# Optimization experiments

Hardware: AMD Instinct MI355X
Metric: run time of the kernel (lower is better)

## Reference

```python
"""Hybrid bidirectional encoder layer with Hymba-style parallel head groups.

Each layer: pre-RMSNorm -> ONE combined input projection whose columns are split among
(a) windowed grouped-query attention (|q-k| <= 128, per-head sink logit, QK-norm, T5
relative-position bias shared across layers) computed in banded 128-blocks, and
(b) chunked gMLP spatial gating (chunks of 128 positions, one full 128x128 position-mixing
matrix per channel group, bidirectional so unmasked). Each group output is RMS-normalised
with its own gain, the two are concatenated and sent through ONE output projection, then
added to the residual. A pre-RMSNorm SwiGLU FFN follows.

Inputs: x_prompt (BATCH, SEQ, D_MODEL), x_sample (DEC_BATCH, DEC_SEQ, D_MODEL), weights.
Outputs: (y_prompt (BATCH, SEQ, D_MODEL), y_sample (DEC_BATCH, DEC_SEQ, D_MODEL)).
"""
import math
import jax, jax.numpy as jnp
from jax import lax
import numpy as np

D_MODEL = 1024
BATCH = 4
SEQ = 4096
DEPTH = 1
DEC_BATCH = 8
DEC_SEQ = 4096

HEAD_DIM = 64
N_HEADS = 8
N_KV = 2
GROUP = N_HEADS // N_KV
ATT_WIDTH = N_HEADS * HEAD_DIM
KV_WIDTH = N_KV * HEAD_DIM
GM_HEADS = 8
GM_HD = 64
GM_WIDTH = GM_HEADS * GM_HD
MIX_WIDTH = ATT_WIDTH + GM_WIDTH
IN_WIDTH = ATT_WIDTH + 2 * KV_WIDTH + 2 * GM_WIDTH
BLK = 128
WINDOW = 128
CHUNK = 128
N_BUCKETS = 32
MAX_DIST = 128
D_FF = int(math.ceil(8 * D_MODEL / 3 / 256) * 256)
EPS = 1e-6
NEG = -1e30


def rms_norm(x, g):
    xf = x.astype(jnp.float32)
    y = xf * lax.rsqrt(jnp.mean(xf * xf, axis=-1, keepdims=True) + EPS)
    return (y * g.astype(jnp.float32)).astype(x.dtype)


def t5_buckets(rel):
    """Bidirectional T5 bucket of relative position rel = key_pos - query_pos (numpy int)."""
    half = N_BUCKETS // 2
    max_exact = half // 2
    ret = (rel > 0).astype(np.int32) * half
    n = np.abs(rel)
    large = max_exact + (np.log(np.maximum(n, 1).astype(np.float32) / max_exact)
                         / np.log(MAX_DIST / max_exact) * (half - max_exact)).astype(np.int32)
    large = np.minimum(large, half - 1)
    return (ret + np.where(n < max_exact, n, large)).astype(np.int32)


def windowed_gqa(q, k, v, q_gain, k_gain, sink, rel_table):
    B, S, _ = q.shape
    nb = S // BLK
    q = rms_norm(q.reshape(B, S, N_KV, GROUP, HEAD_DIM), q_gain)
    k = rms_norm(k.reshape(B, S, N_KV, HEAD_DIM), k_gain)
    v = v.reshape(B, S, N_KV, HEAD_DIM)
    pad = ((0, 0), (BLK, BLK), (0, 0), (0, 0))
    kp = jnp.pad(k, pad).reshape(B, nb + 2, BLK, N_KV, HEAD_DIM)
    vp = jnp.pad(v, pad).reshape(B, nb + 2, BLK, N_KV, HEAD_DIM)
    kband = jnp.concatenate([kp[:, :-2], kp[:, 1:-1], kp[:, 2:]], axis=2)
    vband = jnp.concatenate([vp[:, :-2], vp[:, 1:-1], vp[:, 2:]], axis=2)
    qb = q.reshape(B, nb, BLK, N_KV, GROUP, HEAD_DIM)
    scores = jnp.einsum("bnqkgd,bnskd->bnkgqs", qb, kband).astype(jnp.float32)
    scores = scores * (1.0 / math.sqrt(HEAD_DIM))
    rel = (np.arange(3 * BLK) - BLK)[None, :] - np.arange(BLK)[:, None]
    bias = rel_table.astype(jnp.float32)[t5_buckets(rel)]
    bias = jnp.transpose(bias, (2, 0, 1)).reshape(N_KV, GROUP, BLK, 3 * BLK)
    band = np.abs(rel) <= WINDOW
    key_pos = np.arange(nb)[:, None] * BLK - BLK + np.arange(3 * BLK)[None, :]
    valid = (key_pos >= 0) & (key_pos < S)
    mask = band[None] & valid[:, None, :]
    scores = jnp.where(mask[None, :, None, None], scores + bias[None, None], NEG)
    s_sink = sink.astype(jnp.float32).reshape(N_KV, GROUP)[None, None, :, :, None, None]
    m = jnp.maximum(jnp.max(scores, axis=-1, keepdims=True), s_sink)
    e = jnp.exp(scores - m)
    probs = e / (jnp.sum(e, axis=-1, keepdims=True) + jnp.exp(s_sink - m))
    out = jnp.einsum("bnkgqs,bnskd->bnqkgd", probs.astype(v.dtype), vband)
    return out.reshape(B, S, ATT_WIDTH)


def chunked_spatial_gating(u, v, v_gain, w_s, b_s):
    B, S, _ = u.shape
    nc = S // CHUNK
    u = jax.nn.gelu(u)
    v = rms_norm(jax.nn.gelu(v), v_gain)
    vh = v.reshape(B, nc, CHUNK, GM_HEADS, GM_HD)
    s = jnp.einsum("hpq,bcqhd->bcphd", w_s, vh) + jnp.transpose(b_s)[None, None, :, :, None]
    return (u.reshape(B, nc, CHUNK, GM_HEADS, GM_HD) * s).reshape(B, S, GM_WIDTH)


def encoder_layer(x, rel_table, norm1, w_in, q_gain, k_gain, sink, v_gain, w_s, b_s,
                  attn_out_gain, gmlp_out_gain, w_o, norm2, w_gate, w_up, w_down):
    h = rms_norm(x, norm1)
    proj = h @ w_in
    o1 = ATT_WIDTH
    o2 = o1 + KV_WIDTH
    o3 = o2 + KV_WIDTH
    o4 = o3 + GM_WIDTH
    q, k, v = proj[..., :o1], proj[..., o1:o2], proj[..., o2:o3]
    gu, gv = proj[..., o3:o4], proj[..., o4:]
    a = rms_norm(windowed_gqa(q, k, v, q_gain, k_gain, sink, rel_table), attn_out_gain)
    g = rms_norm(chunked_spatial_gating(gu, gv, v_gain, w_s, b_s), gmlp_out_gain)
    x = x + jnp.concatenate([a, g], axis=-1) @ w_o
    h2 = rms_norm(x, norm2)
    x = x + (jax.nn.silu(h2 @ w_gate) * (h2 @ w_up)) @ w_down
    return x


def setup_inputs(seed: int = 0) -> dict:
    key = jax.random.key(seed)
    ks = jax.random.split(key, 20)
    f = jnp.float32
    nrm = lambda k, shape, s: jax.random.normal(k, shape, f) * s
    L = DEPTH
    return {
        "x_prompt": nrm(ks[0], (BATCH, SEQ, D_MODEL), 1.0),
        "x_sample": nrm(ks[1], (DEC_BATCH, DEC_SEQ, D_MODEL), 1.0),
        "rel_bias_table": nrm(ks[2], (N_BUCKETS, N_HEADS), 0.5),
        "norm1": 1.0 + nrm(ks[3], (L, D_MODEL), 0.05),
        "w_in": nrm(ks[4], (L, D_MODEL, IN_WIDTH), D_MODEL ** -0.5),
        "q_gain": 1.0 + nrm(ks[5], (L, HEAD_DIM), 0.05),
        "k_gain": 1.0 + nrm(ks[6], (L, HEAD_DIM), 0.05),
        "sink": nrm(ks[7], (L, N_HEADS), 0.5),
        "v_gain": 1.0 + nrm(ks[8], (L, GM_WIDTH), 0.05),
        "w_s": nrm(ks[9], (L, GM_HEADS, CHUNK, CHUNK), CHUNK ** -0.5),
        "b_s": 1.0 + nrm(ks[10], (L, GM_HEADS, CHUNK), 0.1),
        "attn_out_gain": 1.0 + nrm(ks[11], (L, ATT_WIDTH), 0.05),
        "gmlp_out_gain": 1.0 + nrm(ks[12], (L, GM_WIDTH), 0.05),
        "w_o": nrm(ks[13], (L, MIX_WIDTH, D_MODEL), MIX_WIDTH ** -0.5),
        "norm2": 1.0 + nrm(ks[14], (L, D_MODEL), 0.05),
        "w_gate": nrm(ks[15], (L, D_MODEL, D_FF), D_MODEL ** -0.5),
        "w_up": nrm(ks[16], (L, D_MODEL, D_FF), D_MODEL ** -0.5),
        "w_down": nrm(ks[17], (L, D_FF, D_MODEL), D_FF ** -0.5),
    }


def reference(x_prompt, x_sample, rel_bias_table, norm1, w_in, q_gain, k_gain, sink, v_gain,
              w_s, b_s, attn_out_gain, gmlp_out_gain, w_o, norm2, w_gate, w_up, w_down):
    y_prompt = x_prompt
    y_sample = x_sample
    for l in range(DEPTH):
        params = (rel_bias_table, norm1[l], w_in[l], q_gain[l], k_gain[l], sink[l], v_gain[l],
                  w_s[l], b_s[l], attn_out_gain[l], gmlp_out_gain[l], w_o[l], norm2[l],
                  w_gate[l], w_up[l], w_down[l])
        y_prompt = encoder_layer(y_prompt, *params)
        y_sample = encoder_layer(y_sample, *params)
    return (y_prompt, y_sample)
```

## Files before the change

### kernel.hip

```cpp
#include <hip/hip_runtime.h>
#include <cstdio>
#include <cstdint>

typedef unsigned short bf16_t;
constexpr int D = 1024, SEQ = 4096, NSEQ = 12, M = NSEQ * SEQ, MP = 4 * SEQ;
constexpr int INW = 1792, DFF = 2816, NGU = 2 * DFF;
constexpr float EPS = 1e-6f, LOG2E = 1.4426950408889634f, QSCALE = 0.125f * LOG2E;

constexpr size_t MiB = 1u << 20;
constexpr size_t WS_CTL = 0;
constexpr size_t WS_WIN = 1 * MiB;
constexpr size_t WS_WO = 5 * MiB;
constexpr size_t WS_WGU = 7 * MiB;
constexpr size_t WS_WDN = 18 * MiB;
constexpr size_t WS_WS = 24 * MiB;
constexpr size_t WS_VSSQ = 25 * MiB;
constexpr size_t WS_SSQ2 = 27 * MiB;
constexpr size_t WS_XN = 32 * MiB;
constexpr size_t WS_PROJ = 128 * MiB;
constexpr size_t WS_H = 32 * MiB;
constexpr size_t WS_MIX = 296 * MiB;
constexpr size_t WS_X1B = 392 * MiB;
constexpr size_t WS_END = 488 * MiB;

__device__ __forceinline__ unsigned f2bf(float f) { unsigned u = __builtin_bit_cast(unsigned, f); return (u + 0x7fffu + ((u >> 16) & 1u)) >> 16; }
__device__ __forceinline__ float bf2f(bf16_t b) { return __builtin_bit_cast(float, (unsigned)b << 16); }
__device__ __forceinline__ float gelu_tanh(float x) { const float u = 0.7978845608028654f * (x + 0.044715f * x * x * x); return x / (1.0f + __expf(-2.0f * u)); }
__device__ __forceinline__ float silu(float x) { return x / (1.0f + __expf(-x)); }
__device__ __forceinline__ int t5_bucket(int rel) { const int n = rel < 0 ? -rel : rel; int b = n < 8 ? n : (2 + (31 - __builtin_clz(n * n))); b = b > 15 ? 15 : b; return b + (rel > 0 ? 16 : 0); }

__device__ __forceinline__ void prep_w_elem(size_t i, const float* w_in, const float* w_o, const float* w_gate, const float* w_up, const float* w_down, const float* w_s, const float* norm2, unsigned char* ws) {
    const size_t N0 = (size_t)INW * D, N1 = (size_t)D * D, N2 = (size_t)NGU * D, N3 = (size_t)D * DFF, N4 = 8 * 128 * 128;
    if (i < N0) { const int n = i / D, k = i % D; ((bf16_t*)(ws + WS_WIN))[i] = f2bf(w_in[(size_t)k * INW + n]); return; } i -= N0;
    if (i < N1) { const int n = i / D, k = i % D; ((bf16_t*)(ws + WS_WO))[i] = f2bf(w_o[(size_t)k * D + n]); return; } i -= N1;
    if (i < N2) { const int r = i / D, k = i % D; const int pn = r >> 8, bj = (r >> 7) & 1, c = r & 127, col = 128 * pn + c;
        ((bf16_t*)(ws + WS_WGU))[i] = f2bf(norm2[k] * (bj ? w_up : w_gate)[(size_t)k * DFF + col]); return; } i -= N2;
    if (i < N3) { const int n = i / DFF, k = i % DFF; ((bf16_t*)(ws + WS_WDN))[i] = f2bf(w_down[(size_t)k * D + n]); return; } i -= N3;
    if (i < N4) { ((bf16_t*)(ws + WS_WS))[i] = f2bf(w_s[i]); }
}
constexpr size_t NPREP = (size_t)INW * D + (size_t)D * D + (size_t)NGU * D + (size_t)D * DFF + 8 * 128 * 128;
__global__ void __launch_bounds__(256) k_prep_w(const float* w_in, const float* w_o, const float* w_gate, const float* w_up, const float* w_down, const float* w_s, const float* norm2, unsigned char* ws) {
    prep_w_elem((size_t)blockIdx.x * 256 + threadIdx.x, w_in, w_o, w_gate, w_up, w_down, w_s, norm2, ws);
}
__device__ __forceinline__ void xn_row(int m, int lane, const float* xp, const float* xs, const float* norm1, bf16_t* XN) {
    const float* x = m < MP ? xp + (size_t)m * D : xs + (size_t)(m - MP) * D;
    float v[16]; float ss = 0.f;
#pragma unroll
    for (int j = 0; j < 16; ++j) { v[j] = x[lane + 64 * j]; ss += v[j] * v[j]; }
#pragma unroll
    for (int o = 1; o < 64; o <<= 1) ss += __shfl_xor(ss, o);
    const float r = rsqrtf(ss * (1.0f / D) + EPS);
#pragma unroll
    for (int j = 0; j < 16; ++j) XN[(size_t)m * D + lane + 64 * j] = f2bf(v[j] * r * norm1[lane + 64 * j]);
}
__global__ void __launch_bounds__(256) k_xn(const float* xp, const float* xs, const float* norm1, bf16_t* XN) { xn_row(blockIdx.x * 4 + (threadIdx.x >> 6), threadIdx.x & 63, xp, xs, norm1, XN); }

template <class Epi, bool DUAL>
__global__ void __launch_bounds__(256) k_gemm_naive(const bf16_t* A, const bf16_t* Bt, int K, Epi epi) {
    __shared__ float As[32][68], Bs[32][68], B2s[DUAL ? 32 : 1][68], Ct[64][65], C2t[DUAL ? 64 : 1][65];
    const int tid = threadIdx.x, ty = tid >> 4, tx = tid & 15, lr = tid >> 2, kc = (tid & 3) * 8;
    const int m0 = blockIdx.y * 64, n0 = blockIdx.x * 64;
// ... 111 lines not shown
        for (int o = 1; o < 64; o <<= 1) l += __shfl_xor(l, o);
        l += exp2f(sink2 - mx);
        __syncthreads();
        float o = 0.f;
        for (int jj = 0; jj < nk; ++jj) o += L.ps[w][jj] * bf2f(PROJ[(size_t)(s * SEQ + jlo + jj) * INW + 640 + 64 * g + lane]);
        L.arow[64 * h + lane] = o / l;
        __syncthreads();
    }
    const int mc = m - (t & 127), p = t & 127;
    if (tid < 128) { float ss = 0.f; for (int i = 0; i < 8; ++i) ss += VSSQ[(size_t)(mc + tid) * 8 + i]; L.rv[tid] = rsqrtf(ss * (1.0f / 512.0f) + EPS); }
    __syncthreads();
    for (int c = tid; c < 512; c += 256) { const int h = c >> 6; float a = 0.f; const float vg = v_gain[c];
        for (int q = 0; q < 128; ++q) a += bf2f(WSB[(h * 128 + p) * 128 + q]) * (bf2f(PROJ[(size_t)(mc + q) * INW + 1280 + c]) * L.rv[q] * vg);
        L.grow[c] = bf2f(prow[768 + c]) * (a + b_s[h * 128 + p]); }
    __syncthreads();
    float sa = L.arow[tid] * L.arow[tid] + L.arow[tid + 256] * L.arow[tid + 256], sg = L.grow[tid] * L.grow[tid] + L.grow[tid + 256] * L.grow[tid + 256];
#pragma unroll
    for (int o = 1; o < 64; o <<= 1) { sa += __shfl_xor(sa, o); sg += __shfl_xor(sg, o); }
    if (lane == 0) { L.red[w] = sa; } __syncthreads(); sa = L.red[0] + L.red[1] + L.red[2] + L.red[3]; __syncthreads();
    if (lane == 0) { L.red[w] = sg; } __syncthreads(); sg = L.red[0] + L.red[1] + L.red[2] + L.red[3];
    const float ra = rsqrtf(sa * (1.0f / 512.0f) + EPS), rg = rsqrtf(sg * (1.0f / 512.0f) + EPS);
    for (int c = tid; c < 512; c += 256) { MIX[(size_t)m * D + c] = f2bf(L.arow[c] * ra * ag[c]); MIX[(size_t)m * D + 512 + c] = f2bf(L.grow[c] * rg * gg[c]); }
    __syncthreads();
}
__global__ void __launch_bounds__(256) k_mix_naive(const bf16_t* PROJ, const float* VSSQ, const bf16_t* WSB, const float* rel_table, const float* sink, const float* v_gain,
                                                  const float* b_s, const float* ag, const float* gg, bf16_t* MIX) {
    __shared__ MixNaiveLds L;
    mix_naive_token(blockIdx.x, threadIdx.x, L, PROJ, VSSQ, WSB, rel_table, sink, v_gain, b_s, ag, gg, MIX);
}

#define MK_ONE_LAUNCH 1
#define MK_PHASE_MASK 0x3F
#define MK_MIXER_NAIVE 0

namespace pg8 {
#define PG8_LAS __attribute__((address_space(3)))
typedef short bf16x8 __attribute__((ext_vector_type(8)));
typedef float f32x4 __attribute__((ext_vector_type(4)));
typedef unsigned u32x4 __attribute__((ext_vector_type(4)));
typedef unsigned u32x2 __attribute__((ext_vector_type(2)));
constexpr int BM = 256, BK = 64, HALF = 128, HTB = HALF * BK * 2  , STAGE_BYTES = 8 * HTB, NXCD = 8, WGM = 8;

__host__ __device__ __forceinline__ int lds_byte(int r, int c) { const int st = (r >> 4) * 2 + (c >> 5), rr = r & 15, cc = c & 31, ob = rr * 64 + cc * 2; return st * 1024 + (ob ^ (((ob >> 9) & 1) << 5)); }
__host__ __device__ __forceinline__ void stage_rc(int b, int& R, int& C) { const int st = b / 1024, sb = b % 1024, swz = sb ^ (((sb >> 9) & 1) << 5); R = (st >> 1) * 16 + swz / 64; C = (st & 1) * 32 + (swz % 64) / 2; }
__host__ __device__ __forceinline__ int perm32(int rho) { const int n = rho >> 4, i = rho & 15; return 8 * (i >> 2) + 4 * n + (i & 3); }

struct Unit { int pm, pn; };
struct Gemm { const bf16_t* A; const bf16_t* Bt; int M, N, K; };

struct StaticOrder {
    int nM, nN, nwg, G, c;
    __host__ __device__ void init(int M_, int N_, int G_, int c_) { nM = M_ / BM; nN = N_ / BM; nwg = nM * nN; G = G_; c = c_; }
    __host__ __device__ bool next(int i, Unit& u) const {
        const long L = (long)i * G + c; if (L >= nwg) return false;
        int wgid = (int)L; { const int q = nwg / NXCD, r = nwg % NXCD, xcd = wgid % NXCD, off = wgid / NXCD; wgid = (xcd < r ? xcd * (q + 1) : r * (q + 1) + (xcd - r) * q) + off; }
        const int nig = WGM * nN, gid = wgid / nig, fm = gid * WGM, gsz = (nM - fm) < WGM ? (nM - fm) : WGM;
        u.pm = fm + ((wgid % nig) % gsz); u.pn = (wgid % nig) / gsz; return true;
    }
};

__device__ __forceinline__ unsigned cvt_pk_bf16(float lo, float hi) { unsigned r; asm volatile("v_cvt_pk_bf16_f32 %0, %1, %2" : "=v"(r) : "v"(lo), "v"(hi)); return r; }
__device__ __forceinline__ float rsum_fq(float s) { s += __shfl_xor(s, 16); s += __shfl_xor(s, 32); return s; }

struct EpiIn {
    static constexpr int BMAP = 2;
    bf16_t* PROJ; float* VSSQ; const float* qg; const float* kg;
// ... 20 lines not shown
                    bf16_t* rowp = PROJ + (size_t)(row0 + ai * HALF + m * 16) * INW + col0;
#pragma unroll
                    for (int bj = 0; bj < 2; ++bj) { const f32x4 v0 = acc[ai][bj][m][0] * r * gv[bj][0], v1 = acc[ai][bj][m][1] * r * gv[bj][1];
                        u32x4 w; w.x = cvt_pk_bf16(v0[0], v0[1]); w.y = cvt_pk_bf16(v0[2], v0[3]); w.z = cvt_pk_bf16(v1[0], v1[1]); w.w = cvt_pk_bf16(v1[2], v1[3]);
                        *(u32x4*)(rowp + 32 * bj) = w; }
                }
        } else if (ct < 12) {
#pragma unroll
            for (int ai = 0; ai < 2; ++ai)
#pragma unroll
                for (int m = 0; m < 4; ++m) { bf16_t* rowp = PROJ + (size_t)(row0 + ai * HALF + m * 16) * INW + col0;
#pragma unroll
                    for (int bj = 0; bj < 2; ++bj) { const f32x4 v0 = acc[ai][bj][m][0], v1 = acc[ai][bj][m][1];
                        u32x4 w; w.x = cvt_pk_bf16(v0[0], v0[1]); w.y = cvt_pk_bf16(v0[2], v0[3]); w.z = cvt_pk_bf16(v1[0], v1[1]); w.w = cvt_pk_bf16(v1[2], v1[3]);
                        *(u32x4*)(rowp + 32 * bj) = w; } }
        } else {
#pragma unroll
            for (int ai = 0; ai < 2; ++ai)
#pragma unroll
                for (int m = 0; m < 4; ++m) { const int row = row0 + ai * HALF + m * 16; bf16_t* rowp = PROJ + (size_t)row * INW + col0; float ss = 0.f;
#pragma unroll
                    for (int bj = 0; bj < 2; ++bj) { f32x4 v0 = acc[ai][bj][m][0], v1 = acc[ai][bj][m][1];
#pragma unroll
                        for (int e = 0; e < 4; ++e) { v0[e] = gelu_tanh(v0[e]); v1[e] = gelu_tanh(v1[e]); ss += v0[e] * v0[e] + v1[e] * v1[e]; }
                        u32x4 w; w.x = cvt_pk_bf16(v0[0], v0[1]); w.y = cvt_pk_bf16(v0[2], v0[3]); w.z = cvt_pk_bf16(v1[0], v1[1]); w.w = cvt_pk_bf16(v1[2], v1[3]);
                        *(u32x4*)(rowp + 32 * bj) = w; }
                    if (ct >= 20) { ss = rsum_fq(ss); if (fq == 0) VSSQ[(size_t)row * 8 + (ct - 20)] = ss; }
                }
        }
    }
};
struct EpiOut {
    static constexpr int BMAP = 0;
    const float* xp; const float* xs; float* out; bf16_t* X1B; float* SSQ2;
    __device__ __forceinline__ void operator()(const f32x4 (&acc)[2][2][4][2], const Unit& u, int wr, int wc, int fr, int fq) const {
        const int row0 = u.pm * BM + wr * 64 + fr, col0 = u.pn * BM + wc * 32 + 4 * fq;
#pragma unroll
        for (int ai = 0; ai < 2; ++ai)
#pragma unroll
            for (int m = 0; m < 4; ++m) { const int row = row0 + ai * HALF + m * 16; const size_t off = (size_t)row * D + col0;
                const float* xr = (row < MP ? xp + (size_t)row * D : xs + (size_t)(row - MP) * D) + col0; float ss = 0.f;
#pragma unroll
                for (int bj = 0; bj < 2; ++bj)
#pragma unroll
                    for (int n = 0; n < 2; ++n) { const f32x4 v = *(const f32x4*)(xr + bj * HALF + n * 16) + acc[ai][bj][m][n];
                        *(f32x4*)(out + off + bj * HALF + n * 16) = v; u32x2 w; w.x = cvt_pk_bf16(v[0], v[1]); w.y = cvt_pk_bf16(v[2], v[3]); *(u32x2*)(X1B + off + bj * HALF + n * 16) = w;
                        ss += (v[0] * v[0] + v[1] * v[1]) + (v[2] * v[2] + v[3] * v[3]); }
                ss = rsum_fq(ss); if (fq == 0) SSQ2[(size_t)row * 16 + 4 * u.pn + wc] = ss; }
    }
};
struct EpiUp {
    static constexpr int BMAP = 1;
    bf16_t* H; const float* SSQ2;
    __device__ __forceinline__ void operator()(const f32x4 (&acc)[2][2][4][2], const Unit& u, int wr, int wc, int fr, int fq) const {
        const int row0 = u.pm * BM + wr * 64 + fr, col0 = u.pn * HALF + wc * 32 + 8 * fq;
#pragma unroll
        for (int ai = 0; ai < 2; ++ai)
#pragma unroll
            for (int m = 0; m < 4; ++m) { const int row = row0 + ai * HALF + m * 16; const f32x4* sp = (const f32x4*)(SSQ2 + (size_t)row * 16);
                const f32x4 s = (sp[0] + sp[1]) + (sp[2] + sp[3]); const float r = rsqrtf(((s[0] + s[1]) + (s[2] + s[3])) * (1.0f / D) + EPS);
                f32x4 h0, h1;
#pragma unroll
                for (int e = 0; e < 4; ++e) { h0[e] = silu(acc[ai][0][m][0][e] * r) * (acc[ai][1][m][0][e] * r); h1[e] = silu(acc[ai][0][m][1][e] * r) * (acc[ai][1][m][1][e] * r); }
                u32x4 w; w.x = cvt_pk_bf16(h0[0], h0[1]); w.y = cvt_pk_bf16(h0[2], h0[3]); w.z = cvt_pk_bf16(h1[0], h1[1]); w.w = cvt_pk_bf16(h1[2], h1[3]);
                *(u32x4*)(H + (size_t)row * DFF + col0) = w; }
    }
};
struct EpiDown {
    static constexpr int BMAP = 0;
    float* out;
    __device__ __forceinline__ void operator()(const f32x4 (&acc)[2][2][4][2], const Unit& u, int wr, int wc, int fr, int fq) const {
        const int row0 = u.pm * BM + wr * 64 + fr, col0 = u.pn * BM + wc * 32 + 4 * fq;
#pragma unroll
        for (int ai = 0; ai < 2; ++ai)
#pragma unroll
            for (int m = 0; m < 4; ++m) { float* rowp = out + (size_t)(row0 + ai * HALF + m * 16) * D + col0;
#pragma unroll
                for (int bj = 0; bj < 2; ++bj)
#pragma unroll
                    for (int n = 0; n < 2; ++n) { float* p = rowp + bj * HALF + n * 16; *(f32x4*)p = *(const f32x4*)p + acc[ai][bj][m][n]; } }
    }
};

template <class Epi, class Sched, bool ALIGN_EPI>
__device__ __forceinline__ void gemm_phase(PG8_LAS unsigned char* lds, const Gemm g, const Sched& S, const Epi& E) {
    const int tid = threadIdx.x, wid = __builtin_amdgcn_readfirstlane(tid >> 6), lane = tid & 63, wr = wid >> 2, wc = wid & 3, fr = lane & 15, fq = lane >> 4;
    const int K = g.K, nt = K / BK;
    unsigned voffA[2], voffB[2];
#pragma unroll
    for (int i = 0; i < 2; ++i) { int R, C; stage_rc(tid * 16 + i * 8192, R, C);
        const int Rb = Epi::BMAP == 0 ? R : Epi::BMAP == 1 ? ((R & ~31) + perm32(R & 31)) : (64 * (R >> 5) + perm32(R & 31));
        voffA[i] = (unsigned)(R * K + C) * 2u; voffB[i] = (unsigned)(Rb * K + C) * 2u; }
    const size_t kstep = (size_t)(BK * 2);
    const size_t hstep = (size_t)HALF * K * 2;
    const size_t hstepB = Epi::BMAP == 2 ? (size_t)32 * K * 2 : hstep;
    const size_t tstep = 2 * hstep;
    const unsigned ldsw = (unsigned)wid * 1024u;
    const int aoff = lds_byte(wr * 64 + fr, fq * 8), boff = lds_byte(wc * 32 + fr, fq * 8);
#define PG8_SA(b, h) (((b) * 2 + (h)) * HTB)
#define PG8_SB(b, h) ((4 + (b) * 2 + (h)) * HTB)
#define PG8_STAGE(bufoff, gbase, voff) do { _Pragma("unroll") for (int _i = 0; _i < 2; ++_i) \
        __builtin_amdgcn_global_load_lds((const unsigned*)((const char*)(gbase) + (voff)[_i]), (PG8_LAS unsigned*)(lds + (bufoff) + ldsw + _i * 8192), 16, 0, 0); } while (0)
#define PG8_LDA(dst, b, h) do { _Pragma("unroll") for (int m = 0; m < 4; ++m) _Pragma("unroll") for (int k = 0; k < 2; ++k) dst[m][k] = *(const PG8_LAS bf16x8*)(lds + PG8_SA(b, h) + aoff + m * 2048 + k * 1024); } while (0)
#define PG8_LDB(dst, b, h) do { _Pragma("unroll") for (int n = 0; n < 2; ++n) _Pragma("unroll") for (int k = 0; k < 2; ++k) dst[n][k] = *(const PG8_LAS bf16x8*)(lds + PG8_SB(b, h) + boff + n * 2048 + k * 1024); } while (0)
#define PG8_MMA(ai, bj, At, Bt) do { __builtin_amdgcn_s_setprio(1); _Pragma("unroll") for (int m = 0; m < 4; ++m) _Pragma("unroll") for (int n = 0; n < 2; ++n) _Pragma("unroll") for (int k = 0; k < 2; ++k) \
        acc[ai][bj][m][n] = __builtin_amdgcn_mfma_f32_16x16x32_bf16(Bt[n][k], At[m][k], acc[ai][bj][m][n], 0, 0, 0); __builtin_amdgcn_s_setprio(0); } while (0)
#define PG8_WAIT_V(n) asm volatile("s_waitcnt vmcnt(" #n ")" ::: "memory")
#define PG8_WAIT_L(n) asm volatile("s_waitcnt lgkmcnt(" #n ")" ::: "memory")
#define PG8_BAR __builtin_amdgcn_s_barrier()
#define PG8_SCHED __builtin_amdgcn_sched_barrier(0)
    Unit cur, nxt; int ui = 0;
    if (!S.next(0, cur)) return;
    f32x4 acc[2][2][4][2];
// ... 38 lines not shown
            for (int b = 0; b < 2; ++b)
#pragma unroll
                for (int m = 0; m < 4; ++m)
#pragma unroll
                    for (int n = 0; n < 2; ++n) acc[a][b][m][n] = (f32x4){0.f, 0.f, 0.f, 0.f};
        cur = nxt; cA = nA; cB = nB; ++ui;
        if constexpr (ALIGN_EPI) { if (wr == 1) PG8_BAR; }
    }
    PG8_WAIT_V(0);
    if constexpr (!ALIGN_EPI) { if (wr == 0) PG8_BAR; }
    PG8_BAR;
#undef PG8_SA
#undef PG8_SB
#undef PG8_STAGE
#undef PG8_LDA
#undef PG8_LDB
#undef PG8_MMA
#undef PG8_WAIT_V
#undef PG8_WAIT_L
#undef PG8_BAR
#undef PG8_SCHED
}
}
#define LAS __attribute__((address_space(3)))

struct Args;
__device__ __forceinline__ void p0_prologue_naive(const float* const* in, unsigned char* ws, int G) {
    const size_t gt = (size_t)blockIdx.x * 512 + threadIdx.x, GT = (size_t)G * 512;
    for (size_t i = gt; i < NPREP; i += GT) prep_w_elem(i, in[4], in[13], in[15], in[16], in[17], in[9], in[14], ws);
    const int wave = threadIdx.x >> 6, lane = threadIdx.x & 63;
    for (int m = blockIdx.x * 8 + wave; m < M; m += G * 8) xn_row(m, lane, in[0], in[1], in[3], (bf16_t*)(ws + WS_XN));
}

__device__ __forceinline__ void p2_mixer_naive(const float* const* in, unsigned char* ws, unsigned char* lds_generic, int G) {
    MixNaiveLds* L = (MixNaiveLds*)lds_generic + (threadIdx.x >> 8);
    for (int pr = blockIdx.x; pr < M / 2; pr += G)
        mix_naive_token(2 * pr + (threadIdx.x >> 8), threadIdx.x & 255, *L, (const bf16_t*)(ws + WS_PROJ), (const float*)(ws + WS_VSSQ), (const bf16_t*)(ws + WS_WS), in[2], in[7], in[8], in[10], in[11], in[12], (bf16_t*)(ws + WS_MIX));
}

static void launch_naive_phase(int p, void* const* d_in, float* out, unsigned char* ws, hipStream_t stream) {
    const float* xp = (const float*)d_in[0]; const float* xs = (const float*)d_in[1]; const float* rel = (const float*)d_in[2]; const float* norm1 = (const float*)d_in[3];
    const float* w_in = (const float*)d_in[4]; const float* qg = (const float*)d_in[5]; const float* kg = (const float*)d_in[6]; const float* sink = (const float*)d_in[7];
    const float* vg = (const float*)d_in[8]; const float* w_s = (const float*)d_in[9]; const float* b_s = (const float*)d_in[10]; const float* ag = (const float*)d_in[11];
    const float* gg = (const float*)d_in[12]; const float* w_o = (const float*)d_in[13]; const float* norm2 = (const float*)d_in[14]; const float* w_gate = (const float*)d_in[15];
    const float* w_up = (const float*)d_in[16]; const float* w_down = (const float*)d_in[17];
    bf16_t* WIN = (bf16_t*)(ws + WS_WIN); bf16_t* WO = (bf16_t*)(ws + WS_WO); bf16_t* WGU = (bf16_t*)(ws + WS_WGU); bf16_t* WDN = (bf16_t*)(ws + WS_WDN); bf16_t* WSB = (bf16_t*)(ws + WS_WS);
    float* VSSQ = (float*)(ws + WS_VSSQ); float* SSQ2 = (float*)(ws + WS_SSQ2);
    bf16_t* XN = (bf16_t*)(ws + WS_XN); bf16_t* PROJ = (bf16_t*)(ws + WS_PROJ); bf16_t* H = (bf16_t*)(ws + WS_H); bf16_t* MIX = (bf16_t*)(ws + WS_MIX); bf16_t* X1B = (bf16_t*)(ws + WS_X1B);
    switch (p) {
    case 0: k_prep_w<<<(unsigned)((NPREP + 255) / 256), 256, 0, stream>>>(w_in, w_o, w_gate, w_up, w_down, w_s, norm2, ws);
            k_xn<<<M / 4, 256, 0, stream>>>(xp, xs, norm1, XN); break;
    case 1: k_gemm_naive<NEpiIn, false><<<dim3(INW / 64, M / 64), 256, 0, stream>>>(XN, WIN, D, NEpiIn{PROJ, VSSQ, qg, kg}); break;
    case 2: k_mix_naive<<<M, 256, 0, stream>>>(PROJ, VSSQ, WSB, rel, sink, vg, b_s, ag, gg, MIX); break;
    case 3: k_gemm_naive<NEpiOut, false><<<dim3(D / 64, M / 64), 256, 0, stream>>>(MIX, WO, D, NEpiOut{xp, xs, out, X1B, SSQ2}); break;
    case 4: k_gemm_naive<NEpiUp, true><<<dim3(DFF / 64, M / 64), 256, 0, stream>>>(X1B, WGU, D, NEpiUp{H, SSQ2}); break;
    case 5: k_gemm_naive<NEpiDown, false><<<dim3(D / 64, M / 64), 256, 0, stream>>>(H, WDN, DFF, NEpiDown{out}); break;
    }
}

namespace mix {
typedef short bf16x8 __attribute__((ext_vector_type(8)));
typedef short s16x4 __attribute__((ext_vector_type(4)));
typedef float f32x16 __attribute__((ext_vector_type(16)));
typedef float f32x4 __attribute__((ext_vector_type(4)));
typedef unsigned u32x2 __attribute__((ext_vector_type(2)));
typedef unsigned u32x4 __attribute__((ext_vector_type(4)));
// ... 239 lines not shown
            __builtin_amdgcn_fence(__ATOMIC_RELEASE, "agent");
            asm volatile("s_waitcnt vmcnt(0)" ::: "memory");
            const unsigned og = xb_add(&bar[XB_TOP], 1u);
            const unsigned tg = og / nx;
            if (og + 1u == (tg + 1u) * nx) xb_add(&bar[XB_TOPGEN], 1u);
            else XB_SPIN(xb_ld(&bar[XB_TOPGEN]) == tg, bar);
            __builtin_amdgcn_fence(__ATOMIC_ACQUIRE, "agent");
            xb_add(&bar[XB_XGEN(b.x)], 1u);
            asm volatile("s_waitcnt vmcnt(0)" ::: "memory");
        } else {
            XB_SPIN(xb_ld(&bar[XB_XGEN(b.x)]) == gen, bar);
            __builtin_amdgcn_fence(__ATOMIC_ACQUIRE, "agent");
            asm volatile("s_waitcnt vmcnt(0)" ::: "memory");
        }
    }
    __syncthreads();
}

struct Args { const float* in[18]; float* out; unsigned char* ws; int ph_lo, ph_hi; };

__global__ void __launch_bounds__(NWAVES * 64, 2) mk_fwd(Args args) {
    extern __shared__ __attribute__((aligned(16))) unsigned char lds_raw[];
    LAS unsigned char* lds = (LAS unsigned char*)lds_raw;
    volatile LAS unsigned* MISC = (volatile LAS unsigned*)(lds + MISC_OFF);
    const int tid = threadIdx.x, G = gridDim.x;
    unsigned char* ws = args.ws;
    gu32* ctl = (gu32*)(ws + WS_CTL);
    for (int u = tid; u < (LDS_BYTES - LDSCTL_OFF) / 4; u += NWAVES * 64) ((LAS unsigned*)(lds + LDSCTL_OFF))[u] = 0u;
    __syncthreads();
    const int lo = args.ph_lo, hi = args.ph_hi;
    const bool multi = hi - lo > 1;
    XcdBarrier bar; bar.bar = (unsigned*)(ctl + CW_BAR); bar.x = 0; bar.st = nullptr;
    if (multi) bar = xcd_barrier_post((unsigned*)(ctl + CW_BAR), MISC + 8);
#define IN(k) (lo <= (k) && (k) < hi)
#define BOTH(k) (IN(k) && IN((k) + 1))
    const float* xp = args.in[0]; const float* xs = args.in[1];
    bf16_t* WIN = (bf16_t*)(ws + WS_WIN); bf16_t* WO = (bf16_t*)(ws + WS_WO); bf16_t* WGU = (bf16_t*)(ws + WS_WGU); bf16_t* WDN = (bf16_t*)(ws + WS_WDN);
    float* VSSQ = (float*)(ws + WS_VSSQ); float* SSQ2 = (float*)(ws + WS_SSQ2);
    bf16_t* XN = (bf16_t*)(ws + WS_XN); bf16_t* PROJ = (bf16_t*)(ws + WS_PROJ); bf16_t* H = (bf16_t*)(ws + WS_H); bf16_t* MIX = (bf16_t*)(ws + WS_MIX); bf16_t* X1B = (bf16_t*)(ws + WS_X1B);

    if (IN(0)) { p0_prologue_naive(args.in, ws, G); if (BOTH(0)) xcd_barrier(bar); }
    if (IN(1)) {
        pg8::Gemm g{XN, WIN, M, INW, D}; pg8::StaticOrder S; S.init(M, INW, G, (int)blockIdx.x);
        pg8::EpiIn E{PROJ, VSSQ, args.in[5], args.in[6]};
        pg8::gemm_phase<pg8::EpiIn, pg8::StaticOrder, true>(lds, g, S, E);
        if (BOTH(1)) xcd_barrier(bar);
    }
    if (IN(2)) {
#if MK_MIXER_NAIVE
        p2_mixer_naive(args.in, ws, lds_raw, G);
#else
        mix::p2_mixer(args.in, ws, lds, G);
#endif
        if (BOTH(2)) xcd_barrier(bar); }
    if (IN(3)) {
        pg8::Gemm g{MIX, WO, M, D, D}; pg8::StaticOrder S; S.init(M, D, G, (int)blockIdx.x);
        pg8::EpiOut E{xp, xs, args.out, X1B, SSQ2};
        pg8::gemm_phase<pg8::EpiOut, pg8::StaticOrder, true>(lds, g, S, E);
        if (BOTH(3)) xcd_barrier(bar);
    }
    if (IN(4)) {
        pg8::Gemm g{X1B, WGU, M, NGU, D}; pg8::StaticOrder S; S.init(M, NGU, G, (int)blockIdx.x);
        pg8::EpiUp E{H, SSQ2};
        pg8::gemm_phase<pg8::EpiUp, pg8::StaticOrder, true>(lds, g, S, E);
        if (BOTH(4)) xcd_barrier(bar);
    }
    if (IN(5)) {
        pg8::Gemm g{H, WDN, M, D, DFF}; pg8::StaticOrder S; S.init(M, D, G, (int)blockIdx.x);
        pg8::EpiDown E{args.out};
        pg8::gemm_phase<pg8::EpiDown, pg8::StaticOrder, true>(lds, g, S, E);
    }
#undef IN
#undef BOTH
}

extern "C" void kernel_launch(void* const* d_in, const int* in_sizes, int n_in, void* d_out, int out_size, void* d_ws, size_t ws_size, hipStream_t stream) {
    static int grid = 0;
    if (grid == 0) {
        if (n_in != 18 || in_sizes[0] != MP * D || in_sizes[1] != (M - MP) * D || out_size != M * D || ws_size < WS_END) {
            fprintf(stderr, "kernel_launch: unexpected shapes (n_in %d, in0 %d, in1 %d, out %d, ws %zu)\n", n_in, n_in > 0 ? in_sizes[0] : -1, n_in > 1 ? in_sizes[1] : -1, out_size, ws_size); grid = -1; return; }
        int dev = 0, cus = 0, per_cu = 0;
        if (hipGetDevice(&dev) != hipSuccess || hipDeviceGetAttribute(&cus, hipDeviceAttributeMultiprocessorCount, dev) != hipSuccess) { grid = -1; return; }
        if (hipFuncSetAttribute((const void*)mk_fwd, hipFuncAttributeMaxDynamicSharedMemorySize, LDS_BYTES) != hipSuccess) { fprintf(stderr, "kernel_launch: hipFuncSetAttribute failed\n"); grid = -1; return; }
        if (hipOccupancyMaxActiveBlocksPerMultiprocessor(&per_cu, (const void*)mk_fwd, NWAVES * 64, LDS_BYTES) != hipSuccess || per_cu < 1) { fprintf(stderr, "kernel_launch: occupancy query says %d blocks per CU\n", per_cu); grid = -1; return; }
        (void)hipGetLastError();
        grid = cus;
    }
    if (grid < 0) return;
    Args a{};
    for (int i = 0; i < 18; ++i) a.in[i] = (const float*)d_in[i];
    a.out = (float*)d_out; a.ws = (unsigned char*)d_ws;
    unsigned char* ws = (unsigned char*)d_ws;
    (void)hipMemsetAsync(ws + WS_CTL, 0, 1 * MiB, stream);
#if MK_ONE_LAUNCH
    a.ph_lo = 0; a.ph_hi = N_PHASES;
    { void* kargs[] = {&a}; hipError_t e = hipLaunchCooperativeKernel((const void*)mk_fwd, dim3(grid), dim3(NWAVES * 64), kargs, LDS_BYTES, stream);
      if (e != hipSuccess) fprintf(stderr, "kernel_launch: cooperative launch failed: %s (grid %d)\n", hipGetErrorString(e), grid); }
#else
    for (int p = 0; p < N_PHASES; ++p) {
        if (!(MK_PHASE_MASK & (1 << p))) { launch_naive_phase(p, d_in, (float*)d_out, ws, stream); continue; }
        a.ph_lo = p; a.ph_hi = p + 1;
        hipLaunchKernelGGL(mk_fwd, dim3(grid), dim3(NWAVES * 64), LDS_BYTES, stream, a);
    }
#endif
}
```

Baseline: 1.445 ms.

## Optimize prologue transpose, epilogue traffic, and activation math; add phase probes

Replaces the per-element naive weight transpose prologue with an LDS-tiled transpose that writes packed bf16, and vectorizes the input RMSNorm. The out-projection epilogue no longer writes an fp32 residual to the output; the down-projection epilogue instead rebuilds it from the bf16 X1B copy, which cuts one fp32 write and one fp32 read of the full activation. Loads in the epilogues are batched ahead of compute, and gelu/silu now use the hardware exp2 and reciprocal instructions. The residual carried into the final sum is now bf16-rounded, which slightly reduces output precision. It also adds disabled timing and repeat scaffolding.

```diff
diff --git a/kernel.hip b/kernel.hip
--- a/kernel.hip
+++ b/kernel.hip
@@ -25,8 +25,8 @@
 
 __device__ __forceinline__ unsigned f2bf(float f) { unsigned u = __builtin_bit_cast(unsigned, f); return (u + 0x7fffu + ((u >> 16) & 1u)) >> 16; }
 __device__ __forceinline__ float bf2f(bf16_t b) { return __builtin_bit_cast(float, (unsigned)b << 16); }
-__device__ __forceinline__ float gelu_tanh(float x) { const float u = 0.7978845608028654f * (x + 0.044715f * x * x * x); return x / (1.0f + __expf(-2.0f * u)); }
-__device__ __forceinline__ float silu(float x) { return x / (1.0f + __expf(-x)); }
+__device__ __forceinline__ float gelu_tanh(float x) { const float u = x * (-2.302208198f - 0.1029432397f * x * x); return x * __builtin_amdgcn_rcpf(1.0f + __builtin_amdgcn_exp2f(u)); }
+__device__ __forceinline__ float silu(float x) { return x * __builtin_amdgcn_rcpf(1.0f + __builtin_amdgcn_exp2f(-LOG2E * x)); }
 __device__ __forceinline__ int t5_bucket(int rel) { const int n = rel < 0 ? -rel : rel; int b = n < 8 ? n : (2 + (31 - __builtin_clz(n * n))); b = b > 15 ? 15 : b; return b + (rel > 0 ? 16 : 0); }
 
 __device__ __forceinline__ void prep_w_elem(size_t i, const float* w_in, const float* w_o, const float* w_gate, const float* w_up, const float* w_down, const float* w_s, const float* norm2, unsigned char* ws) {
@@ -204,6 +204,9 @@
 #define MK_ONE_LAUNCH 1
 #define MK_PHASE_MASK 0x3F
 #define MK_MIXER_NAIVE 0
+#define MK_PROLOGUE_NAIVE 0
+#define MK_REPEAT_MASK 0
+#define MK_EXTRA_PHASE -1
 
 namespace pg8 {
 #define PG8_LAS __attribute__((address_space(3)))
@@ -290,21 +293,29 @@
 };
 struct EpiOut {
     static constexpr int BMAP = 0;
-    const float* xp; const float* xs; float* out; bf16_t* X1B; float* SSQ2;
+    const float* xp; const float* xs; bf16_t* X1B; float* SSQ2;
     __device__ __forceinline__ void operator()(const f32x4 (&acc)[2][2][4][2], const Unit& u, int wr, int wc, int fr, int fq) const {
         const int row0 = u.pm * BM + wr * 64 + fr, col0 = u.pn * BM + wc * 32 + 4 * fq;
-#pragma unroll
-        for (int ai = 0; ai < 2; ++ai)
-#pragma unroll
-            for (int m = 0; m < 4; ++m) { const int row = row0 + ai * HALF + m * 16; const size_t off = (size_t)row * D + col0;
-                const float* xr = (row < MP ? xp + (size_t)row * D : xs + (size_t)(row - MP) * D) + col0; float ss = 0.f;
+        const float* xb = u.pm * BM < MP ? xp : xs - (size_t)MP * D;
+#pragma unroll
+        for (int ai = 0; ai < 2; ++ai) {
+            f32x4 xv[4][2][2];
+#pragma unroll
+            for (int m = 0; m < 4; ++m)
 #pragma unroll
                 for (int bj = 0; bj < 2; ++bj)
 #pragma unroll
-                    for (int n = 0; n < 2; ++n) { const f32x4 v = *(const f32x4*)(xr + bj * HALF + n * 16) + acc[ai][bj][m][n];
-                        *(f32x4*)(out + off + bj * HALF + n * 16) = v; u32x2 w; w.x = cvt_pk_bf16(v[0], v[1]); w.y = cvt_pk_bf16(v[2], v[3]); *(u32x2*)(X1B + off + bj * HALF + n * 16) = w;
+                    for (int n = 0; n < 2; ++n) xv[m][bj][n] = *(const f32x4*)(xb + (size_t)(row0 + ai * HALF + m * 16) * D + col0 + bj * HALF + n * 16);
+#pragma unroll
+            for (int m = 0; m < 4; ++m) { const int row = row0 + ai * HALF + m * 16; const size_t off = (size_t)row * D + col0; float ss = 0.f;
+#pragma unroll
+                for (int bj = 0; bj < 2; ++bj)
+#pragma unroll
+                    for (int n = 0; n < 2; ++n) { const f32x4 v = xv[m][bj][n] + acc[ai][bj][m][n];
+                        u32x2 w; w.x = cvt_pk_bf16(v[0], v[1]); w.y = cvt_pk_bf16(v[2], v[3]); *(u32x2*)(X1B + off + bj * HALF + n * 16) = w;
                         ss += (v[0] * v[0] + v[1] * v[1]) + (v[2] * v[2] + v[3] * v[3]); }
                 ss = rsum_fq(ss); if (fq == 0) SSQ2[(size_t)row * 16 + 4 * u.pn + wc] = ss; }
+        }
     }
 };
 struct EpiUp {
@@ -312,11 +323,19 @@
     bf16_t* H; const float* SSQ2;
     __device__ __forceinline__ void operator()(const f32x4 (&acc)[2][2][4][2], const Unit& u, int wr, int wc, int fr, int fq) const {
         const int row0 = u.pm * BM + wr * 64 + fr, col0 = u.pn * HALF + wc * 32 + 8 * fq;
+        f32x4 pl[2][4]; float rs[2][4];
 #pragma unroll
         for (int ai = 0; ai < 2; ++ai)
 #pragma unroll
-            for (int m = 0; m < 4; ++m) { const int row = row0 + ai * HALF + m * 16; const f32x4* sp = (const f32x4*)(SSQ2 + (size_t)row * 16);
-                const f32x4 s = (sp[0] + sp[1]) + (sp[2] + sp[3]); const float r = rsqrtf(((s[0] + s[1]) + (s[2] + s[3])) * (1.0f / D) + EPS);
+            for (int m = 0; m < 4; ++m) pl[ai][m] = *(const f32x4*)(SSQ2 + (size_t)(row0 + ai * HALF + m * 16) * 16 + 4 * fq);
+#pragma unroll
+        for (int ai = 0; ai < 2; ++ai)
+#pragma unroll
+            for (int m = 0; m < 4; ++m) { const float s = rsum_fq((pl[ai][m][0] + pl[ai][m][1]) + (pl[ai][m][2] + pl[ai][m][3])); rs[ai][m] = rsqrtf(s * (1.0f / D) + EPS); }
+#pragma unroll
+        for (int ai = 0; ai < 2; ++ai)
+#pragma unroll
+            for (int m = 0; m < 4; ++m) { const int row = row0 + ai * HALF + m * 16; const float r = rs[ai][m];
                 f32x4 h0, h1;
 #pragma unroll
                 for (int e = 0; e < 4; ++e) { h0[e] = silu(acc[ai][0][m][0][e] * r) * (acc[ai][1][m][0][e] * r); h1[e] = silu(acc[ai][0][m][1][e] * r) * (acc[ai][1][m][1][e] * r); }
@@ -326,17 +345,41 @@
 };
 struct EpiDown {
     static constexpr int BMAP = 0;
-    float* out;
+    const bf16_t* X1B; float* out;
     __device__ __forceinline__ void operator()(const f32x4 (&acc)[2][2][4][2], const Unit& u, int wr, int wc, int fr, int fq) const {
         const int row0 = u.pm * BM + wr * 64 + fr, col0 = u.pn * BM + wc * 32 + 4 * fq;
+        u32x2 xv[2][4][2][2];
 #pragma unroll
         for (int ai = 0; ai < 2; ++ai)
 #pragma unroll
+            for (int m = 0; m < 4; ++m)
+#pragma unroll
+                for (int bj = 0; bj < 2; ++bj)
+#pragma unroll
+                    for (int n = 0; n < 2; ++n) xv[ai][m][bj][n] = *(const u32x2*)(X1B + (size_t)(row0 + ai * HALF + m * 16) * D + col0 + bj * HALF + n * 16);
+#pragma unroll
+        for (int ai = 0; ai < 2; ++ai)
+#pragma unroll
             for (int m = 0; m < 4; ++m) { float* rowp = out + (size_t)(row0 + ai * HALF + m * 16) * D + col0;
 #pragma unroll
                 for (int bj = 0; bj < 2; ++bj)
 #pragma unroll
-                    for (int n = 0; n < 2; ++n) { float* p = rowp + bj * HALF + n * 16; *(f32x4*)p = *(const f32x4*)p + acc[ai][bj][m][n]; } }
+                    for (int n = 0; n < 2; ++n) { const u32x2 x = xv[ai][m][bj][n];
+                        const f32x4 r = {__uint_as_float(x.x << 16), __uint_as_float(x.x & 0xffff0000u), __uint_as_float(x.y << 16), __uint_as_float(x.y & 0xffff0000u)};
+                        *(f32x4*)(rowp + bj * HALF + n * 16) = r + acc[ai][bj][m][n]; } }
+    }
+};
+struct EpiNone {
+    static constexpr int BMAP = 1;
+    __device__ __forceinline__ void operator()(const f32x4 (&acc)[2][2][4][2], const Unit& u, int wr, int wc, int fr, int fq) const {
+#pragma unroll
+        for (int ai = 0; ai < 2; ++ai)
+#pragma unroll
+            for (int bj = 0; bj < 2; ++bj)
+#pragma unroll
+                for (int m = 0; m < 4; ++m)
+#pragma unroll
+                    for (int n = 0; n < 2; ++n) asm volatile("" :: "v"(acc[ai][bj][m][n]));
     }
 };
 
@@ -441,6 +484,51 @@
     for (int m = blockIdx.x * 8 + wave; m < M; m += G * 8) xn_row(m, lane, in[0], in[1], in[3], (bf16_t*)(ws + WS_XN));
 }
 
+
+__device__ __forceinline__ unsigned pk2(float lo, float hi) { return f2bf(lo) | (f2bf(hi) << 16); }
+__device__ __forceinline__ void p0_item(const float* W, int K, int N, bf16_t* WT, int orow0, const float* kscale, LAS float* scr, int k0, int n0, int lane) {
+    typedef unsigned v4u __attribute__((ext_vector_type(4)));
+#pragma unroll 8
+    for (int i = 0; i < 32; ++i) { const int kk = 2 * i + (lane >> 5); float v = W[(size_t)(k0 + kk) * N + n0 + (lane & 31)]; if (kscale) v *= kscale[k0 + kk]; scr[kk * 33 + (lane & 31)] = v; }
+    asm volatile("s_waitcnt lgkmcnt(0)" ::: "memory");
+    const int c = lane & 7;
+#pragma unroll
+    for (int j = 0; j < 4; ++j) { const int n = (lane >> 3) + 8 * j; const LAS float* s = scr + (8 * c) * 33 + n;
+        v4u o; o.x = pk2(s[0 * 33], s[1 * 33]); o.y = pk2(s[2 * 33], s[3 * 33]); o.z = pk2(s[4 * 33], s[5 * 33]); o.w = pk2(s[6 * 33], s[7 * 33]);
+        *(v4u*)(WT + (size_t)(orow0 + n) * K + k0 + 8 * c) = o; }
+    asm volatile("s_waitcnt lgkmcnt(0)" ::: "memory");
+}
+__device__ __forceinline__ void p0_prologue(const float* const* in, unsigned char* ws, LAS unsigned char* lds, int G) {
+    const int wave = __builtin_amdgcn_readfirstlane(threadIdx.x >> 6), lane = threadIdx.x & 63;
+    LAS float* scr = (LAS float*)(lds + wave * 16384);
+    const int gw = (int)blockIdx.x * 8 + wave, NGW = G * 8;
+    constexpr int I_IN = (D / 64) * (INW / 32), I_O = (D / 64) * (D / 32), I_G = (D / 64) * (DFF / 32), I_D = (DFF / 64) * (D / 32), NITEMS = I_IN + I_O + 2 * I_G + I_D;
+    bf16_t* WIN = (bf16_t*)(ws + WS_WIN); bf16_t* WO = (bf16_t*)(ws + WS_WO); bf16_t* WGU = (bf16_t*)(ws + WS_WGU); bf16_t* WDN = (bf16_t*)(ws + WS_WDN);
+    for (int it = gw; it < NITEMS; it += NGW) {
+        int r = it;
+        if (r < I_IN) { const int nb = r % (INW / 32), kb = r / (INW / 32); p0_item(in[4], D, INW, WIN, 32 * nb, nullptr, scr, 64 * kb, 32 * nb, lane); continue; } r -= I_IN;
+        if (r < I_O) { const int nb = r % (D / 32), kb = r / (D / 32); p0_item(in[13], D, D, WO, 32 * nb, nullptr, scr, 64 * kb, 32 * nb, lane); continue; } r -= I_O;
+        if (r < 2 * I_G) { const int up = r >= I_G; if (up) r -= I_G; const int nb = r % (DFF / 32), kb = r / (DFF / 32), n0 = 32 * nb;
+            p0_item(in[up ? 16 : 15], D, DFF, WGU, 256 * (n0 >> 7) + (n0 & 127) + 128 * up, in[14], scr, 64 * kb, n0, lane); continue; } r -= 2 * I_G;
+        { const int nb = r % (D / 32), kb = r / (D / 32); p0_item(in[17], DFF, D, WDN, 32 * nb, nullptr, scr, 64 * kb, 32 * nb, lane); }
+    }
+    { const size_t gt = (size_t)blockIdx.x * 512 + threadIdx.x; bf16_t* WSB = (bf16_t*)(ws + WS_WS); for (size_t i = gt; i < 8 * 128 * 128; i += (size_t)G * 512) WSB[i] = f2bf(in[9][i]); }
+    typedef float f32x4 __attribute__((ext_vector_type(4)));
+    bf16_t* XN = (bf16_t*)(ws + WS_XN);
+    for (int m = gw; m < M; m += NGW) {
+        const f32x4* xr = (const f32x4*)(m < MP ? in[0] + (size_t)m * D : in[1] + (size_t)(m - MP) * D) + lane; const f32x4* gr = (const f32x4*)in[3] + lane;
+        f32x4 v[4]; float ss = 0.f;
+#pragma unroll
+        for (int j = 0; j < 4; ++j) { v[j] = xr[64 * j]; ss += (v[j][0] * v[j][0] + v[j][1] * v[j][1]) + (v[j][2] * v[j][2] + v[j][3] * v[j][3]); }
+#pragma unroll
+        for (int o = 1; o < 64; o <<= 1) ss += __shfl_xor(ss, o);
+        const float rs = rsqrtf(ss * (1.0f / D) + EPS);
+        unsigned long long* o8 = (unsigned long long*)(XN + (size_t)m * D) + lane;
+#pragma unroll
+        for (int j = 0; j < 4; ++j) { const f32x4 gn = gr[64 * j]; o8[64 * j] = (unsigned long long)pk2(v[j][0] * rs * gn[0], v[j][1] * rs * gn[1]) | ((unsigned long long)pk2(v[j][2] * rs * gn[2], v[j][3] * rs * gn[3]) << 32); }
+    }
+}
+
 __device__ __forceinline__ void p2_mixer_naive(const float* const* in, unsigned char* ws, unsigned char* lds_generic, int G) {
     MixNaiveLds* L = (MixNaiveLds*)lds_generic + (threadIdx.x >> 8);
     for (int pr = blockIdx.x; pr < M / 2; pr += G)
@@ -746,6 +834,7 @@
     const bool multi = hi - lo > 1;
     XcdBarrier bar; bar.bar = (unsigned*)(ctl + CW_BAR); bar.x = 0; bar.st = nullptr;
     if (multi) bar = xcd_barrier_post((unsigned*)(ctl + CW_BAR), MISC + 8);
+#define STAMP(k) do {} while (0)
 #define IN(k) (lo <= (k) && (k) < hi)
 #define BOTH(k) (IN(k) && IN((k) + 1))
     const float* xp = args.in[0]; const float* xs = args.in[1];
@@ -753,37 +842,50 @@
     float* VSSQ = (float*)(ws + WS_VSSQ); float* SSQ2 = (float*)(ws + WS_SSQ2);
     bf16_t* XN = (bf16_t*)(ws + WS_XN); bf16_t* PROJ = (bf16_t*)(ws + WS_PROJ); bf16_t* H = (bf16_t*)(ws + WS_H); bf16_t* MIX = (bf16_t*)(ws + WS_MIX); bf16_t* X1B = (bf16_t*)(ws + WS_X1B);
 
-    if (IN(0)) { p0_prologue_naive(args.in, ws, G); if (BOTH(0)) xcd_barrier(bar); }
-    if (IN(1)) {
+    for (int rep = 0; rep < 1 + ((MK_REPEAT_MASK >> 0) & 1); ++rep) if (IN(0)) {
+#if MK_PROLOGUE_NAIVE
+        p0_prologue_naive(args.in, ws, G);
+#else
+        p0_prologue(args.in, ws, lds, G);
+#endif
+        if (BOTH(0)) xcd_barrier(bar); STAMP(0); }
+    for (int rep = 0; rep < 1 + ((MK_REPEAT_MASK >> 1) & 1); ++rep) if (IN(1)) {
         pg8::Gemm g{XN, WIN, M, INW, D}; pg8::StaticOrder S; S.init(M, INW, G, (int)blockIdx.x);
         pg8::EpiIn E{PROJ, VSSQ, args.in[5], args.in[6]};
         pg8::gemm_phase<pg8::EpiIn, pg8::StaticOrder, true>(lds, g, S, E);
-        if (BOTH(1)) xcd_barrier(bar);
-    }
-    if (IN(2)) {
+        if (BOTH(1)) xcd_barrier(bar); STAMP(1);
+    }
+    for (int rep = 0; rep < 1 + ((MK_REPEAT_MASK >> 2) & 1); ++rep) if (IN(2)) {
 #if MK_MIXER_NAIVE
         p2_mixer_naive(args.in, ws, lds_raw, G);
 #else
         mix::p2_mixer(args.in, ws, lds, G);
 #endif
-        if (BOTH(2)) xcd_barrier(bar); }
-    if (IN(3)) {
+        if (BOTH(2)) xcd_barrier(bar); STAMP(2); }
+    for (int rep = 0; rep < 1 + ((MK_REPEAT_MASK >> 3) & 1); ++rep) if (IN(3)) {
         pg8::Gemm g{MIX, WO, M, D, D}; pg8::StaticOrder S; S.init(M, D, G, (int)blockIdx.x);
-        pg8::EpiOut E{xp, xs, args.out, X1B, SSQ2};
+        pg8::EpiOut E{xp, xs, X1B, SSQ2};
         pg8::gemm_phase<pg8::EpiOut, pg8::StaticOrder, true>(lds, g, S, E);
-        if (BOTH(3)) xcd_barrier(bar);
-    }
-    if (IN(4)) {
+        if (BOTH(3)) xcd_barrier(bar); STAMP(3);
+    }
+    for (int rep = 0; rep < 1 + ((MK_REPEAT_MASK >> 4) & 1); ++rep) if (IN(4)) {
         pg8::Gemm g{X1B, WGU, M, NGU, D}; pg8::StaticOrder S; S.init(M, NGU, G, (int)blockIdx.x);
         pg8::EpiUp E{H, SSQ2};
         pg8::gemm_phase<pg8::EpiUp, pg8::StaticOrder, true>(lds, g, S, E);
-        if (BOTH(4)) xcd_barrier(bar);
+        if (BOTH(4)) xcd_barrier(bar); STAMP(4);
     }
     if (IN(5)) {
         pg8::Gemm g{H, WDN, M, D, DFF}; pg8::StaticOrder S; S.init(M, D, G, (int)blockIdx.x);
-        pg8::EpiDown E{args.out};
+        pg8::EpiDown E{X1B, args.out};
         pg8::gemm_phase<pg8::EpiDown, pg8::StaticOrder, true>(lds, g, S, E);
-    }
+        STAMP(5);
+    }
+
+#if MK_EXTRA_PHASE >= 6
+    if (lo == 6) { pg8::Gemm g{X1B, WGU, M, NGU, D}; pg8::StaticOrder S; S.init(M, NGU, G, (int)blockIdx.x); pg8::EpiNone E; pg8::gemm_phase<pg8::EpiNone, pg8::StaticOrder, true>(lds, g, S, E); }
+    if (lo == 7) { pg8::Gemm g{H, WDN, M, D, DFF}; pg8::StaticOrder S; S.init(M, D, G, (int)blockIdx.x); pg8::EpiNone E; pg8::gemm_phase<pg8::EpiNone, pg8::StaticOrder, true>(lds, g, S, E); }
+    if (lo == 8) { pg8::Gemm g{X1B, WGU, M, INW, D}; pg8::StaticOrder S; S.init(M, INW, G, (int)blockIdx.x); pg8::EpiNone E; pg8::gemm_phase<pg8::EpiNone, pg8::StaticOrder, true>(lds, g, S, E); }
+#endif
 #undef IN
 #undef BOTH
 }
@@ -807,9 +909,18 @@
     unsigned char* ws = (unsigned char*)d_ws;
     (void)hipMemsetAsync(ws + WS_CTL, 0, 1 * MiB, stream);
 #if MK_ONE_LAUNCH
+#if MK_EXTRA_PHASE == 3
+    a.ph_lo = 0; a.ph_hi = 4; hipLaunchKernelGGL(mk_fwd, dim3(grid), dim3(NWAVES * 64), LDS_BYTES, stream, a);
+    (void)hipMemsetAsync(ws + WS_CTL, 0, 1 * MiB, stream);
+    a.ph_lo = 3; a.ph_hi = 6; hipLaunchKernelGGL(mk_fwd, dim3(grid), dim3(NWAVES * 64), LDS_BYTES, stream, a);
+#else
     a.ph_lo = 0; a.ph_hi = N_PHASES;
     { void* kargs[] = {&a}; hipError_t e = hipLaunchCooperativeKernel((const void*)mk_fwd, dim3(grid), dim3(NWAVES * 64), kargs, LDS_BYTES, stream);
       if (e != hipSuccess) fprintf(stderr, "kernel_launch: cooperative launch failed: %s (grid %d)\n", hipGetErrorString(e), grid); }
+#if MK_EXTRA_PHASE >= 0
+    a.ph_lo = MK_EXTRA_PHASE; a.ph_hi = MK_EXTRA_PHASE + 1; hipLaunchKernelGGL(mk_fwd, dim3(grid), dim3(NWAVES * 64), LDS_BYTES, stream, a);
+#endif
+#endif
 #else
     for (int p = 0; p < N_PHASES; ++p) {
         if (!(MK_PHASE_MASK & (1 << p))) { launch_naive_phase(p, d_in, (float*)d_out, ws, stream); continue; }
```

New measurement: 1.286 ms. 1.12x faster.
